# Optimization experiments

Measured on AMD Instinct MI355X. Metric: run time of the kernel, lower is better.

The kernel has to match this reference:

```python
"""Hybrid autoregressive decoder trunk, DEPTH layers.

Each layer runs three sub-layers, each pre-normalised with RMSNorm and added to the residual stream:
  1. a parallel head-group mixer. One combined input projection is partitioned among three head groups:
     forgetting attention (FoX), stick-breaking attention and mLSTM matrix memory. The group outputs are
     concatenated and passed through one output projection.
  2. 4-head cross-attention into the fixed memory tokens `mem`.
  3. a dense SwiGLU FFN.
A final RMSNorm is applied after the last layer.

Inputs:  x (BATCH, SEQ, D_MODEL), mem (BATCH, MEM_LEN, D_MODEL), per-layer parameters stacked on a leading DEPTH axis.
Output:  (BATCH, SEQ, D_MODEL).
"""
import jax, jax.numpy as jnp
from jax import lax

D_MODEL = 1024
BATCH = 8
SEQ = 2048
DEPTH = 2

HEAD_DIM = 64
FOX_HEADS = 6
SB_HEADS = 4
ML_HEADS = 6
D_FOX = FOX_HEADS * HEAD_DIM
D_SB = SB_HEADS * HEAD_DIM
D_ML = ML_HEADS * HEAD_DIM
D_MIX = D_FOX + D_SB + D_ML
N_IN = 3 * D_FOX + FOX_HEADS + 3 * D_SB + 4 * D_ML + 2 * ML_HEADS
BLOCK_Q = 128
ML_CHUNK = 128
CONV_WIDTH = 4
MEM_LEN = 256
X_HEADS = 4
X_HEAD_DIM = 128
D_X = X_HEADS * X_HEAD_DIM
D_FF = -(-8 * D_MODEL // (3 * 256)) * 256
RMS_EPS = 1e-6


def rms_norm(x, w):
    xf = x.astype(jnp.float32)
    y = xf * lax.rsqrt(jnp.mean(xf * xf, axis=-1, keepdims=True) + RMS_EPS)
    return (y * w.astype(jnp.float32)).astype(x.dtype)


def split_columns(u, sizes):
    idx, acc = [], 0
    for s in sizes[:-1]:
        acc += s
        idx.append(acc)
    return jnp.split(u, idx, axis=-1)


def heads(t, n_heads):
    return t.reshape(t.shape[0], t.shape[1], n_heads, HEAD_DIM)


def query_blocks(t):
    b, s = t.shape[:2]
    return jnp.moveaxis(t.reshape((b, s // BLOCK_Q, BLOCK_Q) + t.shape[2:]), 1, 0)


def unblock(o):
    o = jnp.moveaxis(o, 0, 1)
    return o.reshape((o.shape[0], o.shape[1] * o.shape[2]) + o.shape[3:])


def fox_attention(q, k, v, log_f):
    """Forgetting attention. q,k,v: (B,S,H,Dh); log_f: (B,S,H) float32 log forget gates.
    logit[t,s] = q_t.k_s/sqrt(d) + sum_{s<j<=t} log f_j, causal s<=t."""
    s_len = q.shape[1]
    c = lax.cumsum(log_f, axis=1)
    c_k = jnp.transpose(c, (0, 2, 1))
    kpos = jnp.arange(s_len)
    scale = HEAD_DIM ** -0.5

    def block(args):
        qb, cb, start = args
        qpos = start + jnp.arange(BLOCK_Q)
        logits = jnp.einsum('bqhd,bkhd->bhqk', qb, k).astype(jnp.float32) * scale
        logits = logits + jnp.transpose(cb, (0, 2, 1))[..., None] - c_k[:, :, None, :]
        logits = jnp.where(kpos[None, :] <= qpos[:, None], logits, -jnp.inf)
        p = jax.nn.softmax(logits, axis=-1).astype(v.dtype)
        return jnp.einsum('bhqk,bkhd->bqhd', p, v)

    starts = jnp.arange(s_len // BLOCK_Q, dtype=jnp.int32) * BLOCK_Q
    return unblock(lax.map(block, (query_blocks(q), query_blocks(c), starts)))


def stick_breaking_attention(q, k, v):
    """Stick-breaking attention, strictly causal. q,k,v: (B,S,H,Dh).
    z = q_t.k_s/sqrt(d), A[t,s] = sigmoid(z_ts) * prod_{s<j<t} (1 - sigmoid(z_tj)), s<t."""
    s_len = q.shape[1]
    kpos = jnp.arange(s_len)
    scale = HEAD_DIM ** -0.5

    def block(args):
        qb, start = args
        qpos = start + jnp.arange(BLOCK_Q)
        z = jnp.einsum('bqhd,bkhd->bhqk', qb, k).astype(jnp.float32) * scale
        valid = kpos[None, :] < qpos[:, None]
        log_keep = jnp.where(valid, jax.nn.log_sigmoid(-z), 0.0)
        suffix = lax.cumsum(log_keep, axis=3, reverse=True) - log_keep
        a = jnp.where(valid, jnp.exp(jax.nn.log_sigmoid(z) + suffix), 0.0).astype(v.dtype)
        return jnp.einsum('bhqk,bkhd->bqhd', a, v)

    starts = jnp.arange(s_len // BLOCK_Q, dtype=jnp.int32) * BLOCK_Q
    return unblock(lax.map(block, (query_blocks(q), starts)))


def mlstm_chunkwise(q, k, v, i_pre, f_pre):
    """mLSTM matrix memory in chunkwise-parallel form with running-max stabiliser.
    q,k,v: (B,S,H,Dh); i_pre, f_pre: (B,S,H) gate pre-activations (exp input gate, sigmoid forget gate).
    C_t = f_t C_{t-1} + i_t v_t k_t^T, n_t = f_t n_{t-1} + i_t k_t, h_t = C_t q_t / max(|n_t.q_t|, 1).
    Returns (B,S,H,Dh) float32."""
    b_sz, s_len, n_h, dh = q.shape
    nc = s_len // ML_CHUNK

    def to_chunks(t):
        t = t.astype(jnp.float32).reshape((b_sz, nc, ML_CHUNK, n_h) + t.shape[3:])
        return jnp.moveaxis(jnp.moveaxis(t, 3, 2), 1, 0)

    qc = to_chunks(q)
    kc = to_chunks(k) * (dh ** -0.5)
    vc = to_chunks(v)
    ic = to_chunks(i_pre)
    lfc = jax.nn.log_sigmoid(to_chunks(f_pre))
    tri = jnp.arange(ML_CHUNK)[:, None] >= jnp.arange(ML_CHUNK)[None, :]

    def body(carry, inp):
        c_st, n_st, m_st = carry
        qx, kx, vx, ix, lfx = inp
        b = lax.cumsum(lfx, axis=2)
        g = b[..., -1]
        dlog = jnp.where(tri, b[..., :, None] - b[..., None, :] + ix[..., None, :], -jnp.inf)
        inter = b + m_st[..., None]
        m_t = jnp.maximum(inter, jnp.max(dlog, axis=-1))
        d = jnp.exp(dlog - m_t[..., None])
        sc = jnp.einsum('bhtd,bhsd->bhts', qx, kx) * d
        w_inter = jnp.exp(inter - m_t)
        num = jnp.einsum('bhts,bhsd->bhtd', sc, vx) + w_inter[..., None] * jnp.einsum('bhtk,bhkv->bhtv', qx, c_st)
        den = jnp.sum(sc, axis=-1) + w_inter * jnp.einsum('bhtk,bhk->bht', qx, n_st)
        h = num / jnp.maximum(jnp.abs(den), jnp.exp(-m_t))[..., None]
        src = g[..., None] - b + ix
        m_new = jnp.maximum(g + m_st, jnp.max(src, axis=-1))
        decay = jnp.exp(g + m_st - m_new)
        w = jnp.exp(src - m_new[..., None])
        c_new = decay[..., None, None] * c_st + jnp.einsum('bhs,bhsk,bhsv->bhkv', w, kx, vx)
        n_new = decay[..., None] * n_st + jnp.einsum('bhs,bhsk->bhk', w, kx)
        return (c_new, n_new, m_new), h

    init = (jnp.zeros((b_sz, n_h, dh, dh), jnp.float32),
            jnp.zeros((b_sz, n_h, dh), jnp.float32),
            jnp.zeros((b_sz, n_h), jnp.float32))
    _, h = lax.scan(body, init, (qc, kc, vc, ic, lfc))
    h = jnp.moveaxis(jnp.moveaxis(h, 0, 1), 2, 3)
    return h.reshape(b_sz, s_len, n_h, dh)


def causal_depthwise_conv(x, w):
    return lax.conv_general_dilated(
        x, w.astype(x.dtype)[:, None, :], window_strides=(1,), padding=[(CONV_WIDTH - 1, 0)],
        dimension_numbers=('NWC', 'WIO', 'NWC'), feature_group_count=x.shape[-1])


def hybrid_mixer(xn, w_in, fox_f_b, ml_conv_w, ml_i_b, ml_f_b, ml_norm_w, w_out):
    b_sz, s_len, _ = xn.shape
    u = xn @ w_in
    (fox_q, fox_k, fox_v, fox_f, sb_q, sb_k, sb_v,
     ml_qk, ml_v, ml_o, ml_i, ml_f) = split_columns(
        u, [D_FOX, D_FOX, D_FOX, FOX_HEADS, D_SB, D_SB, D_SB, 2 * D_ML, D_ML, D_ML, ML_HEADS, ML_HEADS])

    fox_log_f = jax.nn.log_sigmoid((fox_f + fox_f_b).astype(jnp.float32))
    y_fox = fox_attention(heads(fox_q, FOX_HEADS), heads(fox_k, FOX_HEADS), heads(fox_v, FOX_HEADS), fox_log_f)

    y_sb = stick_breaking_attention(heads(sb_q, SB_HEADS), heads(sb_k, SB_HEADS), heads(sb_v, SB_HEADS))

    qk = jax.nn.silu(causal_depthwise_conv(ml_qk, ml_conv_w))
    ml_q, ml_k = jnp.split(qk, 2, axis=-1)
    h_ml = mlstm_chunkwise(heads(ml_q, ML_HEADS), heads(ml_k, ML_HEADS), heads(ml_v, ML_HEADS),
                           ml_i + ml_i_b, ml_f + ml_f_b)
    h_ml = h_ml * lax.rsqrt(jnp.mean(h_ml * h_ml, axis=-1, keepdims=True) + RMS_EPS)
    h_ml = h_ml * ml_norm_w.astype(jnp.float32).reshape(ML_HEADS, HEAD_DIM)
    y_ml = (jax.nn.sigmoid(ml_o.astype(jnp.float32)).reshape(b_sz, s_len, ML_HEADS, HEAD_DIM) * h_ml).astype(xn.dtype)

    y = jnp.concatenate([y_fox.reshape(b_sz, s_len, D_FOX),
                         y_sb.reshape(b_sz, s_len, D_SB),
                         y_ml.reshape(b_sz, s_len, D_ML)], axis=-1)
    return y @ w_out


def memory_cross_attention(hn, mem_n, wx_q, wx_kv, wx_o):
    b_sz, s_len, _ = hn.shape
    q = (hn @ wx_q).reshape(b_sz, s_len, X_HEADS, X_HEAD_DIM)
    k, v = jnp.split(mem_n @ wx_kv, 2, axis=-1)
    k = k.reshape(b_sz, -1, X_HEADS, X_HEAD_DIM)
    v = v.reshape(b_sz, -1, X_HEADS, X_HEAD_DIM)
    logits = jnp.einsum('bshd,bmhd->bhsm', q, k).astype(jnp.float32) * (X_HEAD_DIM ** -0.5)
    p = jax.nn.softmax(logits, axis=-1).astype(v.dtype)
    o = jnp.einsum('bhsm,bmhd->bshd', p, v).reshape(b_sz, s_len, D_X)
    return o @ wx_o


def swiglu_ffn(hn, w_gate, w_up, w_down):
    return (jax.nn.silu(hn @ w_gate) * (hn @ w_up)) @ w_down


def setup_inputs(seed: int = 0) -> dict:
    key = jax.random.key(seed)
    ks = jax.random.split(key, 24)

    def normal(k, shape, scale):
        return jax.random.normal(k, shape, jnp.float32) * scale

    def gain(k, shape):
        return 1.0 + 0.02 * jax.random.normal(k, shape, jnp.float32)

    fox_f_b = jnp.linspace(1.0, 4.0, FOX_HEADS, dtype=jnp.float32)[None, :] + normal(ks[3], (DEPTH, FOX_HEADS), 0.1)
    ml_f_b = jnp.linspace(3.0, 6.0, ML_HEADS, dtype=jnp.float32)[None, :] + normal(ks[6], (DEPTH, ML_HEADS), 0.1)
    return {
        "x": normal(ks[0], (BATCH, SEQ, D_MODEL), 1.0),
        "mem": normal(ks[1], (BATCH, MEM_LEN, D_MODEL), 1.0),
        "norm_mix_w": gain(ks[2], (DEPTH, D_MODEL)),
        "w_in": normal(ks[4], (DEPTH, D_MODEL, N_IN), D_MODEL ** -0.5),
        "fox_f_b": fox_f_b,
        "ml_conv_w": normal(ks[5], (DEPTH, CONV_WIDTH, 2 * D_ML), CONV_WIDTH ** -0.5),
        "ml_i_b": normal(ks[7], (DEPTH, ML_HEADS), 0.1),
        "ml_f_b": ml_f_b,
        "ml_norm_w": gain(ks[8], (DEPTH, D_ML)),
        "w_out": normal(ks[9], (DEPTH, D_MIX, D_MODEL), D_MIX ** -0.5),
        "norm_x_w": gain(ks[10], (DEPTH, D_MODEL)),
        "mem_norm_w": gain(ks[11], (DEPTH, D_MODEL)),
        "wx_q": normal(ks[12], (DEPTH, D_MODEL, D_X), D_MODEL ** -0.5),
        "wx_kv": normal(ks[13], (DEPTH, D_MODEL, 2 * D_X), D_MODEL ** -0.5),
        "wx_o": normal(ks[14], (DEPTH, D_X, D_MODEL), D_X ** -0.5),
        "norm_ffn_w": gain(ks[15], (DEPTH, D_MODEL)),
        "w_gate": normal(ks[16], (DEPTH, D_MODEL, D_FF), D_MODEL ** -0.5),
        "w_up": normal(ks[17], (DEPTH, D_MODEL, D_FF), D_MODEL ** -0.5),
        "w_down": normal(ks[18], (DEPTH, D_FF, D_MODEL), D_FF ** -0.5),
        "final_norm_w": gain(ks[19], (D_MODEL,)),
    }


def reference(x, mem, norm_mix_w, w_in, fox_f_b, ml_conv_w, ml_i_b, ml_f_b, ml_norm_w, w_out,
              norm_x_w, mem_norm_w, wx_q, wx_kv, wx_o, norm_ffn_w, w_gate, w_up, w_down, final_norm_w):
    h = x
    for l in range(DEPTH):
        xn = rms_norm(h, norm_mix_w[l])
        h = h + hybrid_mixer(xn, w_in[l], fox_f_b[l], ml_conv_w[l], ml_i_b[l], ml_f_b[l], ml_norm_w[l], w_out[l])
        hn = rms_norm(h, norm_x_w[l])
        mn = rms_norm(mem, mem_norm_w[l])
        h = h + memory_cross_attention(hn, mn, wx_q[l], wx_kv[l], wx_o[l])
        hn = rms_norm(h, norm_ffn_w[l])
        h = h + swiglu_ffn(hn, w_gate[l], w_up[l], w_down[l])
    return rms_norm(h, final_norm_w)
```

## Files before the change

### kernel.hip

```cpp
#include <hip/hip_runtime.h>
#include <hip/hip_cooperative_groups.h>
#include <cstdio>
#include <cstdint>
#include <cmath>
namespace cg = cooperative_groups;
namespace pg8 {
#define PG8_LAS __attribute__((address_space(3)))
typedef unsigned short bf16_t;
typedef short bf16x8 __attribute__((ext_vector_type(8)));
typedef float f32x4 __attribute__((ext_vector_type(4)));
typedef unsigned u32x4 __attribute__((ext_vector_type(4)));
constexpr int BM = 256, BK = 64, HALF = 128, HTB = HALF * BK * 2  , STAGE_BYTES = 8 * HTB, NXCD = 8, WGM = 4;

__host__ __device__ __forceinline__ int lds_byte(int r, int c) { const int st = (r >> 4) * 2 + (c >> 5), rr = r & 15, cc = c & 31, ob = rr * 64 + cc * 2; return st * 1024 + (ob ^ (((ob >> 9) & 1) << 5)); }
__host__ __device__ __forceinline__ void stage_rc(int b, int& R, int& C) { const int st = b / 1024, sb = b % 1024, swz = sb ^ (((sb >> 9) & 1) << 5); R = (st >> 1) * 16 + swz / 64; C = (st & 1) * 32 + (swz % 64) / 2; }
__host__ __device__ __forceinline__ int perm32(int rho) { const int n = rho >> 4, i = rho & 15; return 8 * (i >> 2) + 4 * n + (i & 3); }

struct Unit { int pm, pn; };
struct Gemm { const bf16_t* A; const bf16_t* Bt; int M, N, K; };

struct StaticOrder {
    int nM, nN, nwg, G, c;
    __host__ __device__ void init(int M, int N, int G_, int c_) { nM = M / BM; nN = N / BM; nwg = nM * nN; G = G_; c = c_; }
    __host__ __device__ bool next(int i, Unit& u) const {
// ... 366 lines not shown
    const int bhf = item >> 3, seg = item & 7, b = bhf / 6, h = bhf % 6;
    const float fb = foxb[h];
    const bf16* p = u + ((size_t)b * S + seg * 256 + 4 * lane) * NU + 3456 + h;
    const float L2E = 1.4426950408889634f;
    float l0 = L2E * log_sigmoid_f(bf2f(p[0]) + fb), l1 = L2E * log_sigmoid_f(bf2f(p[NU]) + fb), l2 = L2E * log_sigmoid_f(bf2f(p[2 * NU]) + fb), l3 = L2E * log_sigmoid_f(bf2f(p[3 * NU]) + fb);
    l1 += l0; l2 += l1; l3 += l2;
    float inc = l3;
#pragma unroll
    for (int o = 1; o < 64; o <<= 1) { const float v = __shfl_up(inc, o, 64); if (lane >= o) inc += v; }
    const float ex = inc - l3;
    { float* d = cl + (size_t)bhf * S + seg * 256 + 4 * lane; st_wt64(d, ex + l0, ex + l1); st_wt64(d + 2, ex + l2, ex + l3); }
    if (lane == 63) st_wt32(tot + bhf * 8 + seg, inc);
}
constexpr int PV64 = 144;
__device__ __forceinline__ void attn_mfma_item(const bf16* u, bf16* y, const float* cl, const float* tot, LAS unsigned char* wl, int item, int lane) {
    const int bh = item % 80, qb = 63 - item / 80;
    const bool fox = bh < 48;
    int b, h, qoff, koff, voff, yoff;
    if (fox) { b = bh / 6; h = bh % 6; qoff = h * 64; koff = 384 + h * 64; voff = 768 + h * 64; yoff = h * 64; }
    else { const int rr = bh - 48; b = rr / 4; h = rr % 4; qoff = 1152 + h * 64; koff = 1408 + h * 64; voff = 1664 + h * 64; yoff = 384 + h * 64; }
    const int r = lane & 31, hi = lane >> 5;
    const char* ubc = (const char*)(u + (size_t)b * S * NU);
    const int t = qb * 32 + r;
    const float* clh = cl + (size_t)(fox ? bh : 0) * S;
    s16x8 Qf[4];
    { const unsigned qo = (unsigned)(t * NU + qoff + 8 * hi) * 2u;
#pragma unroll
      for (int d0 = 0; d0 < 4; ++d0) Qf[d0] = *(const s16x8*)(ubc + qo + 32 * d0);
      if (!fox) {
          const float qs = -0.125f * 1.4426950408889634f;
#pragma unroll
          for (int d0 = 0; d0 < 4; ++d0) { const v4u w = __builtin_bit_cast(v4u, Qf[d0]);
              Qf[d0] = pack8(lo_f(w.x) * qs, hi_f(w.x) * qs, lo_f(w.y) * qs, hi_f(w.y) * qs, lo_f(w.z) * qs, hi_f(w.z) * qs, lo_f(w.w) * qs, hi_f(w.w) * qs); } } }
    f32x16 O0, O1;
#pragma unroll
    for (int i = 0; i < 16; ++i) { O0[i] = 0.f; O1[i] = 0.f; }
    float mrun = -1e30f, lsum = 0.f, Rsb = 1.f, Doff = 0.f;
    const float clt = fox ? clh[t] : 0.f;
    LAS float* gl = (LAS float*)(wl + 4608);
    const int trbase = (4 * hi + ((lane >> 2) & 3)) * PV64 + (16 * ((lane >> 4) & 1) + 4 * (lane & 3)) * 2;
    const unsigned lane_off = (unsigned)((lane >> 3) * NU + 8 * (lane & 7)) * 2u;
    v4u kn[4], vn[4]; float gn = 0.f;
    { const char* tb = ubc + (size_t)(qb * 32) * NU * 2;
#pragma unroll
      for (int i = 0; i < 4; ++i) { kn[i] = *(const v4u*)(tb + (size_t)(8 * i * NU + koff) * 2 + lane_off); vn[i] = *(const v4u*)(tb + (size_t)(8 * i * NU + voff) * 2 + lane_off); }
      if (fox) gn = clh[qb * 32 + r]; }
    LAS unsigned char* kl = wl + 4736;
    const int kfoff = r * PV64 + 16 * hi;
    const float SC2 = 0.125f * 1.4426950408889634f;
    { LAS unsigned char* z = wl + 9344 + (lane >> 3) * PV64 + 16 * (lane & 7);
#pragma unroll
      for (int i = 0; i < 4; ++i) *(LAS v4u*)(z + 8 * i * PV64) = (v4u){0u, 0u, 0u, 0u}; }
    s16x8 Pp0 = {0, 0, 0, 0, 0, 0, 0, 0}, Pp1 = {0, 0, 0, 0, 0, 0, 0, 0};
    for (int jt = qb; jt >= 0; --jt) {
        const bool diag = (jt == qb);
        const int vcur = ((qb - jt) & 1) ? 9344 : 0, vprev = 9344 - vcur;
        { LAS unsigned char* dk = kl + (lane >> 3) * PV64 + 16 * (lane & 7); LAS unsigned char* dv = wl + vcur + (lane >> 3) * PV64 + 16 * (lane & 7);
#pragma unroll
          for (int i = 0; i < 4; ++i) { *(LAS v4u*)(dk + 8 * i * PV64) = kn[i]; *(LAS v4u*)(dv + 8 * i * PV64) = vn[i]; } }
        if (fox) gl[r] = -gn;
        if (jt > 0) { const char* tb = ubc + (size_t)((jt - 1) * 32) * NU * 2;
#pragma unroll
          for (int i = 0; i < 4; ++i) { kn[i] = *(const v4u*)(tb + (size_t)(8 * i * NU + koff) * 2 + lane_off); vn[i] = *(const v4u*)(tb + (size_t)(8 * i * NU + voff) * 2 + lane_off); }
          if (fox) gn = clh[(jt - 1) * 32 + r]; }
        s16x8 Kf[4];
#pragma unroll
        for (int d0 = 0; d0 < 4; ++d0) Kf[d0] = *(LAS const s16x8*)(kl + kfoff + 32 * d0);
        LAS const unsigned char* vb = wl + vprev + trbase;
        const s16x8 V00 = cat8(tr_read(vb), tr_read(vb + 8 * PV64)), V01 = cat8(tr_read(vb + 16 * PV64), tr_read(vb + 24 * PV64));
        const s16x8 V10 = cat8(tr_read(vb + 64), tr_read(vb + 8 * PV64 + 64)), V11 = cat8(tr_read(vb + 16 * PV64 + 64), tr_read(vb + 24 * PV64 + 64));
        f32x16 Sx;
#pragma unroll
        for (int i = 0; i < 16; ++i) Sx[i] = 0.f;
        Sx = MFMA32(Kf[0], Qf[0], Sx); O0 = MFMA32(V00, Pp0, O0);
        Sx = MFMA32(Kf[1], Qf[1], Sx); O1 = MFMA32(V10, Pp0, O1);
        Sx = MFMA32(Kf[2], Qf[2], Sx); O0 = MFMA32(V01, Pp1, O0);
        Sx = MFMA32(Kf[3], Qf[3], Sx); O1 = MFMA32(V11, Pp1, O1);
        float P[16];
        if (fox) {
            const float off = clt + Doff;
            float tmax = -1e30f;
#pragma unroll
            for (int g = 0; g < 4; ++g) { const f32x4 ncs = *(LAS const f32x4*)(gl + 8 * g + 4 * hi);
#pragma unroll
                for (int e = 0; e < 4; ++e) P[4 * g + e] = fmaf(SC2, Sx[4 * g + e], ncs[e]); }
            if (diag) {
#pragma unroll
                for (int i = 0; i < 16; ++i) { const int sl = 8 * (i >> 2) + 4 * hi + (i & 3); if (sl > r) P[i] = -1e30f; } }
#pragma unroll
            for (int i = 0; i < 16; ++i) tmax = fmaxf(tmax, P[i]);
            tmax = xh_max(tmax) + off;
            if (__any(tmax > mrun)) {
                const float mnew = fmaxf(mrun, tmax), alpha = __builtin_amdgcn_exp2f(mrun - mnew); lsum *= alpha; mrun = mnew;
#pragma unroll
                for (int i = 0; i < 16; ++i) { O0[i] *= alpha; O1[i] *= alpha; } }
            const float msh = mrun - off; float ps = 0.f;
#pragma unroll
            for (int i = 0; i < 16; ++i) { P[i] = __builtin_amdgcn_exp2f(P[i] - msh); ps += P[i]; }
            lsum += ps;
            if (jt > 0 && ((jt - 1) >> 3) != (jt >> 3)) Doff += tot[bh * 8 + ((jt - 1) >> 3)];
        } else {
            float kp[16], gs[4], go[4]; float T = 1.f;
#pragma unroll
            for (int i = 0; i < 16; ++i) { const float ee = __builtin_amdgcn_exp2f(Sx[i]); const float sig = __builtin_amdgcn_rcpf(1.0f + ee); P[i] = sig; kp[i] = 1.0f - sig; }
            if (diag) {
#pragma unroll
                for (int i = 0; i < 16; ++i) { const int sl = 8 * (i >> 2) + 4 * hi + (i & 3); if (sl >= r) { P[i] = 0.f; kp[i] = 1.f; } } }
#pragma unroll
            for (int g = 0; g < 4; ++g) { gs[g] = (kp[4 * g] * kp[4 * g + 1]) * (kp[4 * g + 2] * kp[4 * g + 3]); T *= gs[g]; }
#pragma unroll
            for (int g = 0; g < 4; ++g) go[g] = xh_other(gs[g]);
            float above = Rsb;
#pragma unroll
            for (int g = 3; g >= 0; --g) {
                float suf = hi == 0 ? above * go[g] : above;
#pragma unroll
                for (int e = 3; e >= 0; --e) { const float a = P[4 * g + e] * suf; suf *= kp[4 * g + e]; P[4 * g + e] = a; }
                above *= gs[g] * go[g];
            }
            Rsb *= xh_prod(T);
        }
        Pp0 = pack8(P[0], P[1], P[2], P[3], P[4], P[5], P[6], P[7]); Pp1 = pack8(P[8], P[9], P[10], P[11], P[12], P[13], P[14], P[15]);
    }
    { LAS const unsigned char* vb = wl + ((qb & 1) ? 9344 : 0) + trbase;
      const s16x8 V00 = cat8(tr_read(vb), tr_read(vb + 8 * PV64)), V01 = cat8(tr_read(vb + 16 * PV64), tr_read(vb + 24 * PV64));
      const s16x8 V10 = cat8(tr_read(vb + 64), tr_read(vb + 8 * PV64 + 64)), V11 = cat8(tr_read(vb + 16 * PV64 + 64), tr_read(vb + 24 * PV64 + 64));
      O0 = MFMA32(V00, Pp0, O0); O1 = MFMA32(V10, Pp0, O1); O0 = MFMA32(V01, Pp1, O0); O1 = MFMA32(V11, Pp1, O1); }
    float inv = 1.0f;
    if (fox) { lsum = xh_sum(lsum); inv = __builtin_amdgcn_rcpf(lsum); }
    char* yb0 = (char*)(y + (size_t)b * S * D); const unsigned yo = (unsigned)(t * D + yoff + 4 * hi) * 2u;
#pragma unroll
    for (int g = 0; g < 4; ++g) {
        unsigned long long w0 = (unsigned long long)cvtpk(O0[4 * g] * inv, O0[4 * g + 1] * inv) | ((unsigned long long)cvtpk(O0[4 * g + 2] * inv, O0[4 * g + 3] * inv) << 32);
        unsigned long long w1 = (unsigned long long)cvtpk(O1[4 * g] * inv, O1[4 * g + 1] * inv) | ((unsigned long long)cvtpk(O1[4 * g + 2] * inv, O1[4 * g + 3] * inv) << 32);
        *(unsigned long long*)(yb0 + yo + 16 * g) = w0; *(unsigned long long*)(yb0 + yo + 64 + 16 * g) = w1; }
}
constexpr int PV128 = 272;
__device__ __forceinline__ void xattn_mfma_item(const bf16* qx, const bf16* kv, bf16* ox, LAS unsigned char* wl, int item, int lane) {
    const int head = item & 3, qblk = item >> 2;
    const int r = lane & 31, hi = lane >> 5;
    const int token = qblk * 32 + r, b = (qblk * 32) / S;
    s16x8 Qf[8];
    { const char* qb_ = (const char*)qx; const unsigned qo = (unsigned)(token * DX + head * 128 + 8 * hi) * 2u;
#pragma unroll
      for (int d0 = 0; d0 < 8; ++d0) Qf[d0] = *(const s16x8*)(qb_ + qo + 32 * d0); }
    f32x16 O[4];
#pragma unroll
    for (int k = 0; k < 4; ++k)
#pragma unroll
        for (int i = 0; i < 16; ++i) O[k][i] = 0.f;
    float mrun = -1e30f, lsum = 0.f;
    const int trbase = (4 * hi + ((lane >> 2) & 3)) * PV128 + (16 * ((lane >> 4) & 1) + 4 * (lane & 3)) * 2;
    const char* kvc = (const char*)(kv + (size_t)b * MEML * 1024);
    const unsigned kfo = (unsigned)(r * 1024 + head * 128 + 8 * hi) * 2u;
    const unsigned vlo = (unsigned)((lane >> 4) * 1024 + 512 + head * 128 + 8 * (lane & 15)) * 2u;
    s16x8 Kn[8]; v4u vn[8];
#pragma unroll
    for (int d0 = 0; d0 < 8; ++d0) Kn[d0] = *(const s16x8*)(kvc + kfo + 32 * d0);
#pragma unroll
    for (int i = 0; i < 8; ++i) vn[i] = *(const v4u*)(kvc + vlo + (size_t)(4 * i) * 2048);
    const float SCX = 0.08838834764831845f * 1.4426950408889634f;
    for (int jt = 0; jt < 8; ++jt) {
        f32x16 Sx;
#pragma unroll
        for (int i = 0; i < 16; ++i) Sx[i] = 0.f;
#pragma unroll
        for (int d0 = 0; d0 < 8; ++d0) Sx = MFMA32(Kn[d0], Qf[d0], Sx);
        { LAS unsigned char* dst = wl + (lane >> 4) * PV128 + 16 * (lane & 15);
#pragma unroll
          for (int i = 0; i < 8; ++i) *(LAS v4u*)(dst + 4 * i * PV128) = vn[i]; }
        if (jt < 7) { const char* tb = kvc + (size_t)((jt + 1) * 32) * 2048;
#pragma unroll
            for (int d0 = 0; d0 < 8; ++d0) Kn[d0] = *(const s16x8*)(tb + kfo + 32 * d0);
#pragma unroll
            for (int i = 0; i < 8; ++i) vn[i] = *(const v4u*)(tb + vlo + (size_t)(4 * i) * 2048); }
        float P[16]; float tmax = -1e30f;
#pragma unroll
// ... 36 lines not shown
    const float ibh = ib[h], fbh = fbias[h];
    f32x16 X[2][2];
#pragma unroll
    for (int a = 0; a < 2; ++a)
#pragma unroll
        for (int bb = 0; bb < 2; ++bb)
#pragma unroll
            for (int i = 0; i < 16; ++i) X[a][bb][i] = 0.f;
    float nk = 0.f, Gsum = 0.f;
    if (OUT) {
        float dec = 1.f;
        for (int cp = c - 1; cp >= 0; --cp) {
            const float* s0 = scratch + (size_t)(bh * 16 + cp) * ML_ITEM_F;
            f32x16 v0[4];
#pragma unroll
            for (int blk = 0; blk < 4; ++blk) v0[blk] = *(const f32x16*)(s0 + blk * 1024 + lane * 16);
            const float n0 = s0[4096 + lane], g0 = s0[4160];
#pragma unroll
            for (int blk = 0; blk < 4; ++blk) X[blk >> 1][blk & 1] += v0[blk] * dec;
            nk += dec * n0;
            dec *= __expf(g0);
        }
    }
    nl[lane] = nk;
    const int trP = (4 * hi + ((lane >> 2) & 3)) * 144 + (16 * ((lane >> 4) & 1) + 4 * (lane & 3)) * 2;
    const int trN = (8 * hi + ((lane >> 2) & 3)) * 144 + (16 * ((lane >> 4) & 1) + 4 * (lane & 3)) * 2;
    for (int j = 0; j < 4; ++j) {
        const int t0 = c * 128 + j * 32, t = t0 + r;
        const bf16* trow = ub + (size_t)t * NU;
        const unsigned short gfr = trow[3468 + h], gir = trow[3462 + h];
        v4u vv[4], rk[5], rq[5];
        { const bf16* vrow = ub + (size_t)(t0 + (lane >> 3)) * NU + 2688 + 64 * h + 8 * (lane & 7);
#pragma unroll
          for (int i = 0; i < 4; ++i) vv[i] = *(const v4u*)(vrow + (size_t)(8 * i) * NU); }
#pragma unroll
        for (int i = 0; i < 5; ++i) { const int p = lane + 64 * i, row = p >> 3, ch8 = p & 7, tt = t0 - 3 + row; const bool ok = (p < 280) && (tt >= 0);
            const bf16* src = ub + (size_t)(ok ? tt : 0) * NU + 1920 + 64 * h + 8 * ch8;
            rk[i] = ok ? *(const v4u*)(src + 384) : (v4u){0u, 0u, 0u, 0u};
            if (OUT) rq[i] = ok ? *(const v4u*)(src) : (v4u){0u, 0u, 0u, 0u}; }
#pragma unroll
        for (int i = 0; i < 5; ++i) { const int p = lane + 64 * i, row = p >> 3, ch8 = p & 7;
            if (p < 280) { *(LAS v4u*)(wl + ML_RAWK + row * 144 + 16 * ch8) = rk[i]; if (OUT) *(LAS v4u*)(wl + ML_RAWQ + row * 144 + 16 * ch8) = rq[i]; } }
        { LAS unsigned char* dst = wl + ML_V + (lane >> 3) * 144 + 16 * (lane & 7);
#pragma unroll
          for (int i = 0; i < 4; ++i) *(LAS v4u*)(dst + 8 * i * 144) = vv[i]; }
        float bl = log_sigmoid_f(bf2f(gfr) + fbh); const float ii = bf2f(gir) + ibh;
#pragma unroll
        for (int o = 1; o < 32; o <<= 1) { const float v = __shfl_up(bl, o, 32); if (r >= o) bl += v; }
        const float g = __shfl(bl, 31, 32), es = ii - bl;
        eb[r] = es; Gsum += g;
        s16x8 Kf[4], Qf[4]; float dq = 0.f;
#pragma unroll
        for (int part = (OUT ? 0 : 1); part < 2; ++part) {
            LAS const unsigned char* raw = wl + (part ? ML_RAWK : ML_RAWQ);
#pragma unroll
            for (int f = 0; f < 4; ++f) { float vals[8];
#pragma unroll
                for (int e = 0; e < 2; ++e) { const int ch = 16 * f + 8 * e + 4 * hi; float a0 = 0.f, a1 = 0.f, a2 = 0.f, a3 = 0.f;
#pragma unroll
                    for (int tap = 0; tap < 4; ++tap) { const unsigned long long xw = *(LAS const unsigned long long*)(raw + (r + tap) * 144 + ch * 2);
                        const f32x4 w = *(LAS const f32x4*)(cw + tap * 128 + part * 64 + ch); const unsigned x0 = (unsigned)xw, x1 = (unsigned)(xw >> 32);
                        a0 += w[0] * lo_f(x0); a1 += w[1] * hi_f(x0); a2 += w[2] * lo_f(x1); a3 += w[3] * hi_f(x1); }
                    const float sc = part ? 0.125f : 1.0f;
                    vals[4 * e + 0] = a0 * sc * __builtin_amdgcn_rcpf(1.0f + __expf(-a0)); vals[4 * e + 1] = a1 * sc * __builtin_amdgcn_rcpf(1.0f + __expf(-a1));
                    vals[4 * e + 2] = a2 * sc * __builtin_amdgcn_rcpf(1.0f + __expf(-a2)); vals[4 * e + 3] = a3 * sc * __builtin_amdgcn_rcpf(1.0f + __expf(-a3));
                    if (OUT && part == 0) { const f32x4 n4 = *(LAS const f32x4*)(nl + ch); dq += vals[4 * e] * n4[0] + vals[4 * e + 1] * n4[1] + vals[4 * e + 2] * n4[2] + vals[4 * e + 3] * n4[3]; } }
                const s16x8 fr = pack8(vals[0], vals[1], vals[2], vals[3], vals[4], vals[5], vals[6], vals[7]);
                if (part) Kf[f] = fr; else Qf[f] = fr; }
        }
        if (OUT) {
            f32x16 Sx;
#pragma unroll
            for (int i = 0; i < 16; ++i) Sx[i] = 0.f;
#pragma unroll
            for (int f = 0; f < 4; ++f) Sx = MFMA32(Kf[f], Qf[f], Sx);
            float P[16]; float den = 0.f;
#pragma unroll
            for (int g4 = 0; g4 < 4; ++g4) { const f32x4 e4 = *(LAS const f32x4*)(eb + 8 * g4 + 4 * hi);
#pragma unroll
                for (int e = 0; e < 4; ++e) { const int sl = 8 * g4 + 4 * hi + e; const float d = (sl <= r) ? __expf(bl + e4[e]) : 0.f; P[4 * g4 + e] = Sx[4 * g4 + e] * d; den += P[4 * g4 + e]; } }
            den = xh_sum(den); dq = xh_sum(dq);
            const float ebt = __expf(bl);
            const float inv = 1.0f / fmaxf(fabsf(den + ebt * dq), 1.0f);
            const s16x8 Pf0 = pack8(P[0], P[1], P[2], P[3], P[4], P[5], P[6], P[7]), Pf1 = pack8(P[8], P[9], P[10], P[11], P[12], P[13], P[14], P[15]);
            unsigned long long ow[8];
#pragma unroll
            for (int vb = 0; vb < 2; ++vb)
#pragma unroll
                for (int g4 = 0; g4 < 4; ++g4) ow[4 * vb + g4] = *(const unsigned long long*)(trow + 3072 + 64 * h + 32 * vb + 8 * g4 + 4 * hi);
            f32x16 H[2]; float ms = 0.f;
#pragma unroll
            for (int vb = 0; vb < 2; ++vb) {
                LAS const unsigned char* vp = wl + ML_V + trP + 64 * vb;
                f32x16 Zi, Zx;
#pragma unroll
                for (int i = 0; i < 16; ++i) { Zi[i] = 0.f; Zx[i] = 0.f; }
                Zi = MFMA32(cat8(tr_read(vp), tr_read(vp + 8 * 144)), Pf0, Zi); Zi = MFMA32(cat8(tr_read(vp + 16 * 144), tr_read(vp + 24 * 144)), Pf1, Zi);
#pragma unroll
                for (int kb = 0; kb < 2; ++kb)
#pragma unroll
                    for (int sp = 0; sp < 2; ++sp) { const f32x16& xx = X[kb][vb];
                        const s16x8 xa = pack8(xx[8 * sp], xx[8 * sp + 1], xx[8 * sp + 2], xx[8 * sp + 3], xx[8 * sp + 4], xx[8 * sp + 5], xx[8 * sp + 6], xx[8 * sp + 7]);
                        Zx = MFMA32(xa, Qf[2 * kb + sp], Zx); }
#pragma unroll
                for (int i = 0; i < 16; ++i) { const float hv = (Zi[i] + ebt * Zx[i]) * inv; H[vb][i] = hv; ms += hv * hv; }
            }
            ms = xh_sum(ms);
            const float rs = rsqrtf(ms * (1.0f / 64.0f) + 1e-6f);
            bf16* yrow = y + ((size_t)b * S + t) * D + 640 + 64 * h;
#pragma unroll
            for (int vb = 0; vb < 2; ++vb)
#pragma unroll
                for (int g4 = 0; g4 < 4; ++g4) { const int v = 32 * vb + 8 * g4 + 4 * hi;
                    const unsigned o0 = (unsigned)ow[4 * vb + g4], o1 = (unsigned)(ow[4 * vb + g4] >> 32);
                    const f32x4 w4 = *(LAS const f32x4*)(nwl + v);
                    const float y0 = H[vb][4 * g4] * rs * w4[0] * sigmoid_f(lo_f(o0)), y1 = H[vb][4 * g4 + 1] * rs * w4[1] * sigmoid_f(hi_f(o0));
                    const float y2 = H[vb][4 * g4 + 2] * rs * w4[2] * sigmoid_f(lo_f(o1)), y3 = H[vb][4 * g4 + 3] * rs * w4[3] * sigmoid_f(hi_f(o1));
                    *(unsigned long long*)(yrow + v) = (unsigned long long)cvtpk(y0, y1) | ((unsigned long long)cvtpk(y2, y3) << 32); }
        }
        { const float wsc = __expf(g + es), eg = __expf(g);
#pragma unroll
// ... 62 lines not shown
        for (int m = gw; m < MROWS; m += NGW) row_to_bf16_ssq(mem + (size_t)m * D, memb + (size_t)m * D, ssqm + (size_t)m * 16, lane);
        { float* prm = (float*)(ws + WS_PRM);
          for (int i = bx * 512 + tid; i < 2 * 8192 + 1024; i += G * 512) {
              float v = 0.f;
              if (i >= 2 * 8192) v = a.in[19][i - 2 * 8192];
              else { const int l = i >> 13, o = i & 8191;
                  if (o < 6) v = a.in[4][l * 6 + o]; else if (o >= 8 && o < 14) v = a.in[6][l * 6 + o - 8]; else if (o >= 16 && o < 22) v = a.in[7][l * 6 + o - 16];
                  else if (o >= 64 && o < 448) v = a.in[8][l * 384 + o - 64]; else if (o >= 512 && o < 3584) v = a.in[5][l * 3072 + o - 512]; }
              prm[i] = v; } }
    }
#define XBAR() do { XcdBarrier xb_; xb_.bar = (unsigned*)(ws + WS_BAR); xb_.x = xb_xcc_id(); xb_.st = (volatile LAS unsigned*)(L + LDS_BARST); xcd_barrier(xb_); } while (0)
    { unsigned char* ws = a.ws; XBAR(); }
    for (int ph = 0; ph < 16; ++ph) {
        const int l = ph >> 3, k = ph & 7;
        size_t zoff = 0; asm volatile("" : "+s"(zoff)); unsigned char* ws = a.ws + zoff;
        const unsigned char* wl = ws + WS_W + (size_t)l * W_LAYER;
        float* ssq = (float*)(ws + WS_SSQP); float* ssqm = (float*)(ws + WS_SSQP + 7 * MiB);
        bf16* ub = (bf16*)(ws + WS_U); bf16* actb = (bf16*)(ws + WS_U); bf16* yb = (bf16*)(ws + WS_Y); bf16* qxb = (bf16*)(ws + WS_QX); bf16* oxb = (bf16*)(ws + WS_OX);
        bf16* hb = (bf16*)(ws + WS_HB); bf16* memb = (bf16*)(ws + WS_MEMB); bf16* kvb = (bf16*)(ws + WS_KV);
        int tid_p = threadIdx.x; asm volatile("" : "+v"(tid_p)); const int lane = tid_p & 63, wave = __builtin_amdgcn_readfirstlane(tid_p >> 6), gw = bx * 8 + wave;
        if (k == 0 || k == 3) {
            const int j0 = (ph == 0) ? 0 : 2;
            for (int j = j0; j < 3; ++j) {
                pg8::Gemm g; pg8::EpiScaleBf16 E; int off = 0;
                if (j < 2) { g = pg8::Gemm{memb, (const bf16*)(ws + WS_W + (size_t)j * W_LAYER + OW_XKV), MROWS, 1024, 1024}; E = pg8::EpiScaleBf16{kvb + (size_t)j * MROWS * 1024, 1024, ssqm}; off = 128 + 32 * j; }
                else if (k == 0) { g = pg8::Gemm{hb, (const bf16*)(wl + OW_IN), M, NU, 1024}; E = pg8::EpiScaleBf16{ub, NU, ssq + (size_t)(3 * l) * M * 16}; }
                else { g = pg8::Gemm{hb, (const bf16*)(wl + OW_XQ), M, DX, 1024}; E = pg8::EpiScaleBf16{qxb, DX, ssq + (size_t)(3 * l + 1) * M * 16}; }
                pg8::OffsetOrder Sc; Sc.init(g.M, g.N, G, bx, off);
                GEMM_PHASE(pg8::EpiScaleBf16, pg8::OffsetOrder, g, Sc, E);
            }
        } else if (k == 2 || k == 5 || k == 7) {
            pg8::Gemm g; pg8::EpiResid E;
            if (k == 2) { g = pg8::Gemm{yb, (const bf16*)(wl + OW_OUT), M, 1024, 1024}; E = pg8::EpiResid{hb, ssq + (size_t)(3 * l + 1) * M * 16}; }
            else if (k == 5) { g = pg8::Gemm{oxb, (const bf16*)(wl + OW_XO), M, 1024, DX}; E = pg8::EpiResid{hb, ssq + (size_t)(3 * l + 2) * M * 16}; }
            else { g = pg8::Gemm{actb, (const bf16*)(wl + OW_DN), M, 1024, DFF}; E = pg8::EpiResid{hb, ssq + (size_t)(3 * l + 3) * M * 16}; }
            pg8::StaticOrder Sc; Sc.init(g.M, g.N, G, bx);
            GEMM_PHASE(pg8::EpiResid, pg8::StaticOrder, g, Sc, E);
        } else if (k == 6) {
            pg8::Gemm g{hb, (const bf16*)(wl + OW_GU), M, 2 * DFF, 1024}; pg8::StaticOrder Sc; Sc.init(M, 2 * DFF, G, bx);
            pg8::EpiSwiglu E{actb, DFF, ssq + (size_t)(3 * l + 2) * M * 16};
            GEMM_PHASE(pg8::EpiSwiglu, pg8::StaticOrder, g, Sc, E);
        } else if (k == 1) {
            const float* prm = (const float*)(ws + WS_PRM) + l * 8192;
            float* mscr = out;
            float* fcl = out + 14 * MiB / 4; float* ftot = out + 15 * MiB / 4;
            const int xcd0 = (int)(xb_xcc_id() & 7u); unsigned okmask = 0u;
            for (int qi = 0; qi < 8; ++qi) {
            const int xcd = (xcd0 + qi) & 7;
            unsigned* ctr = (unsigned*)(ws + WS_BAR + 14336) + 16 * (l * 8 + xcd); unsigned* done = (unsigned*)(ws + WS_BAR + 15360) + 16 * (l * 8 + xcd);
            for (;;) {
                int it = 0; if (lane == 0) it = (int)atomicAdd(ctr, 1u); it = __builtin_amdgcn_readfirstlane(it);
                if (it >= 874) break;
                if (it < 138) {
                    if (it < 90) mlstm_item<false>(ub, yb, mscr, prm + 512, prm + 8, prm + 16, prm + 64, L + wave * ML_WSTRIDE, xcd + 8 * (it / 15), it % 15, lane);
                    else { const int ci = it - 90; fox_cumsum_item(ub, prm, fcl, ftot, (xcd + 8 * (ci >> 3)) * 8 + (ci & 7), lane); }
                    asm volatile("s_waitcnt vmcnt(0)" ::: "memory");
                    if (lane == 0) atomicAdd(done, 1u);
                } else {
                    if (it >= 394 && !((okmask >> xcd) & 1u)) { unsigned sp = 0u;
                        while (__hip_atomic_load(done, __ATOMIC_RELAXED, __HIP_MEMORY_SCOPE_AGENT) < 138u) { __builtin_amdgcn_s_sleep(4); if (++sp > (1u << 21)) break; }
                        __builtin_amdgcn_fence(__ATOMIC_ACQUIRE, "agent"); okmask |= 1u << xcd; }
                    if (it >= 394 && it < 490) { const int ci = it - 394; mlstm_item<true>(ub, yb, mscr, prm + 512, prm + 8, prm + 16, prm + 64, L + wave * ML_WSTRIDE, xcd + 8 * (ci >> 4), 15 - (ci & 15), lane); }
                    else { int aitem; if (it < 394) { const int ai = it - 138; aitem = (ai >> 2) * 80 + 48 + xcd + 8 * (ai & 3); } else { const int ai = it - 490; aitem = (ai / 6) * 80 + xcd + 8 * (ai % 6); }
                        attn_mfma_item(ub, yb, fcl, ftot, L + wave * ML_WSTRIDE, aitem, lane); }
                }
            }
            }
        } else {
            for (int it = gw; it < 2048; it += NGW) xattn_mfma_item(qxb, kvb + (size_t)l * MROWS * 1024, oxb, L + wave * 16384, it, lane);
        }
        XBAR();
    }
    {
        int tid_f = threadIdx.x; asm volatile("" : "+v"(tid_f)); const int lane = tid_f & 63, gw = bx * 8 + __builtin_amdgcn_readfirstlane(tid_f >> 6);
        const float* fw = (const float*)(a.ws + WS_PRM) + 2 * 8192; const float* sq = (const float*)(a.ws + WS_SSQP) + (size_t)6 * M * 16;
        const bf16* hbf = (const bf16*)(a.ws + WS_HB);
        for (int m = gw; m < M; m += NGW) {
            float sm = 0.f; { const f32x4* qp = (const f32x4*)(sq + (size_t)m * 16); const f32x4 q0 = qp[0], q1 = qp[1], q2 = qp[2], q3 = qp[3];
              sm = ((((q0[0] + q0[1]) + (q0[2] + q0[3])) + ((q1[0] + q1[1]) + (q1[2] + q1[3]))) + (((q2[0] + q2[1]) + (q2[2] + q2[3])) + ((q3[0] + q3[1]) + (q3[2] + q3[3])))); }
            const float rs = rsqrtf(sm * (1.0f / 1024.0f) + 1e-6f);
            const unsigned long long* hp = (const unsigned long long*)(hbf + (size_t)m * D) + lane; f32x4* rp = (f32x4*)(out + (size_t)m * D) + lane; const f32x4* wp = (const f32x4*)fw + lane;
#pragma unroll
            for (int j = 0; j < 4; ++j) { const unsigned long long hw = hp[64 * j]; const unsigned h0 = (unsigned)hw, h1 = (unsigned)(hw >> 32); const f32x4 w = wp[64 * j];
                f32x4 v = {lo_f(h0), hi_f(h0), lo_f(h1), hi_f(h1)}; v = v * rs * w; rp[64 * j] = v; }
        }
    }
}

extern "C" void kernel_launch(void* const* d_in, const int* in_sizes, int n_in, void* d_out, int out_size, void* d_ws, size_t ws_size, hipStream_t stream) {
    static int grid = 0;
    if (grid == 0) {
        if (n_in != 20 || out_size != M * D || ws_size < WS_END) { fprintf(stderr, "kernel_launch: unexpected shapes (n_in %d out %d ws %zu)\n", n_in, out_size, ws_size); grid = -1; return; }
        int dev = 0, cus = 0, per_cu = 0;
        hipGetDevice(&dev); hipDeviceGetAttribute(&cus, hipDeviceAttributeMultiprocessorCount, dev);
        if (hipFuncSetAttribute((const void*)mega_fwd, hipFuncAttributeMaxDynamicSharedMemorySize, LDS_BYTES) != hipSuccess) { fprintf(stderr, "kernel_launch: hipFuncSetAttribute failed\n"); grid = -1; return; }
        if (hipOccupancyMaxActiveBlocksPerMultiprocessor(&per_cu, (const void*)mega_fwd, 512, LDS_BYTES) != hipSuccess || per_cu < 1) { fprintf(stderr, "kernel_launch: occupancy query says %d\n", per_cu); (void)hipGetLastError(); per_cu = 1; }
        grid = cus * per_cu;
    }
    if (grid < 0) return;
    Args a{};
    for (int i = 0; i < 20; ++i) a.in[i] = (const float*)d_in[i];
    a.out = (float*)d_out; a.ws = (unsigned char*)d_ws;
    if (hipMemsetAsync((char*)d_ws + WS_BAR, 0, BAR_BYTES, stream) != hipSuccess) { fprintf(stderr, "kernel_launch: memset of the barrier words failed\n"); return; }
    void* args[] = {&a};
    hipError_t e = hipLaunchCooperativeKernel((const void*)mega_fwd, dim3(grid), dim3(512), args, LDS_BYTES, stream);
    if (e != hipSuccess) fprintf(stderr, "kernel_launch: cooperative launch failed: %s (grid %d)\n", hipGetErrorString(e), grid);
}
```

Measured before the change: 1.485 ms.

## Split mixer dependency counters, early-exit saturated stick-breaking, simplify mLSTM conv

The mixer work queue now uses two completion counters, one for FoX cumsum items and one for mLSTM chunk states. FoX attention items wait only on the cumsum counter and are scheduled earlier, and mLSTM output items wait only on the chunk-state counter. This cuts stall time where attention waited on unrelated mLSTM work. Stick-breaking attention now exits its key loop once the remaining break mass is exactly zero across the wave. The mLSTM causal depthwise conv is restructured so each lane computes one channel over all rows, writing activations back to LDS before fragment loads. This reuses inputs across taps but adds extra LDS round trips.

```diff
diff --git a/kernel.hip b/kernel.hip
--- a/kernel.hip
+++ b/kernel.hip
@@ -442,9 +442,10 @@
 #pragma unroll
       for (int i = 0; i < 4; ++i) *(LAS v4u*)(z + 8 * i * PV64) = (v4u){0u, 0u, 0u, 0u}; }
     s16x8 Pp0 = {0, 0, 0, 0, 0, 0, 0, 0}, Pp1 = {0, 0, 0, 0, 0, 0, 0, 0};
+    int vlast = 0;
     for (int jt = qb; jt >= 0; --jt) {
         const bool diag = (jt == qb);
-        const int vcur = ((qb - jt) & 1) ? 9344 : 0, vprev = 9344 - vcur;
+        const int vcur = ((qb - jt) & 1) ? 9344 : 0, vprev = 9344 - vcur; vlast = vcur;
         { LAS unsigned char* dk = kl + (lane >> 3) * PV64 + 16 * (lane & 7); LAS unsigned char* dv = wl + vcur + (lane >> 3) * PV64 + 16 * (lane & 7);
 #pragma unroll
           for (int i = 0; i < 4; ++i) { *(LAS v4u*)(dk + 8 * i * PV64) = kn[i]; *(LAS v4u*)(dv + 8 * i * PV64) = vn[i]; } }
@@ -511,8 +512,9 @@
             Rsb *= xh_prod(T);
         }
         Pp0 = pack8(P[0], P[1], P[2], P[3], P[4], P[5], P[6], P[7]); Pp1 = pack8(P[8], P[9], P[10], P[11], P[12], P[13], P[14], P[15]);
-    }
-    { LAS const unsigned char* vb = wl + ((qb & 1) ? 9344 : 0) + trbase;
+        if (!fox && __all(Rsb == 0.0f)) break;
+    }
+    { LAS const unsigned char* vb = wl + vlast + trbase;
       const s16x8 V00 = cat8(tr_read(vb), tr_read(vb + 8 * PV64)), V01 = cat8(tr_read(vb + 16 * PV64), tr_read(vb + 24 * PV64));
       const s16x8 V10 = cat8(tr_read(vb + 64), tr_read(vb + 8 * PV64 + 64)), V11 = cat8(tr_read(vb + 16 * PV64 + 64), tr_read(vb + 24 * PV64 + 64));
       O0 = MFMA32(V00, Pp0, O0); O1 = MFMA32(V10, Pp0, O1); O0 = MFMA32(V01, Pp1, O0); O1 = MFMA32(V11, Pp1, O1); }
@@ -655,21 +657,25 @@
         s16x8 Kf[4], Qf[4]; float dq = 0.f;
 #pragma unroll
         for (int part = (OUT ? 0 : 1); part < 2; ++part) {
-            LAS const unsigned char* raw = wl + (part ? ML_RAWK : ML_RAWQ);
-#pragma unroll
-            for (int f = 0; f < 4; ++f) { float vals[8];
-#pragma unroll
-                for (int e = 0; e < 2; ++e) { const int ch = 16 * f + 8 * e + 4 * hi; float a0 = 0.f, a1 = 0.f, a2 = 0.f, a3 = 0.f;
-#pragma unroll
-                    for (int tap = 0; tap < 4; ++tap) { const unsigned long long xw = *(LAS const unsigned long long*)(raw + (r + tap) * 144 + ch * 2);
-                        const f32x4 w = *(LAS const f32x4*)(cw + tap * 128 + part * 64 + ch); const unsigned x0 = (unsigned)xw, x1 = (unsigned)(xw >> 32);
-                        a0 += w[0] * lo_f(x0); a1 += w[1] * hi_f(x0); a2 += w[2] * lo_f(x1); a3 += w[3] * hi_f(x1); }
-                    const float sc = part ? 0.125f : 1.0f;
-                    vals[4 * e + 0] = a0 * sc * __builtin_amdgcn_rcpf(1.0f + __expf(-a0)); vals[4 * e + 1] = a1 * sc * __builtin_amdgcn_rcpf(1.0f + __expf(-a1));
-                    vals[4 * e + 2] = a2 * sc * __builtin_amdgcn_rcpf(1.0f + __expf(-a2)); vals[4 * e + 3] = a3 * sc * __builtin_amdgcn_rcpf(1.0f + __expf(-a3));
-                    if (OUT && part == 0) { const f32x4 n4 = *(LAS const f32x4*)(nl + ch); dq += vals[4 * e] * n4[0] + vals[4 * e + 1] * n4[1] + vals[4 * e + 2] * n4[2] + vals[4 * e + 3] * n4[3]; } }
-                const s16x8 fr = pack8(vals[0], vals[1], vals[2], vals[3], vals[4], vals[5], vals[6], vals[7]);
-                if (part) Kf[f] = fr; else Qf[f] = fr; }
+            LAS unsigned char* raw = wl + (part ? ML_RAWK : ML_RAWQ);
+            const float w0 = cw[part * 64 + lane], w1 = cw[128 + part * 64 + lane], w2 = cw[256 + part * 64 + lane], w3 = cw[384 + part * 64 + lane];
+            const float sc = part ? 0.125f : 1.0f;
+            float xv[35];
+#pragma unroll
+            for (int i = 0; i < 35; ++i) xv[i] = bf2f(*(LAS const unsigned short*)(raw + i * 144 + 2 * lane));
+#pragma unroll
+            for (int i = 0; i < 16; ++i) {
+                const float a0 = w0 * xv[2 * i] + w1 * xv[2 * i + 1] + w2 * xv[2 * i + 2] + w3 * xv[2 * i + 3];
+                const float a1 = w0 * xv[2 * i + 1] + w1 * xv[2 * i + 2] + w2 * xv[2 * i + 3] + w3 * xv[2 * i + 4];
+                const unsigned pk = cvtpk(a0 * sc * __builtin_amdgcn_rcpf(1.0f + __expf(-a0)), a1 * sc * __builtin_amdgcn_rcpf(1.0f + __expf(-a1)));
+                *(LAS unsigned short*)(raw + (2 * i) * 144 + 2 * lane) = (unsigned short)pk; *(LAS unsigned short*)(raw + (2 * i + 1) * 144 + 2 * lane) = (unsigned short)(pk >> 16); }
+#pragma unroll
+            for (int f = 0; f < 4; ++f) {
+                const unsigned long long p0 = *(LAS const unsigned long long*)(raw + r * 144 + (16 * f + 4 * hi) * 2), p1 = *(LAS const unsigned long long*)(raw + r * 144 + (16 * f + 8 + 4 * hi) * 2);
+                const v4u fw = {(unsigned)p0, (unsigned)(p0 >> 32), (unsigned)p1, (unsigned)(p1 >> 32)};
+                if (part) Kf[f] = __builtin_bit_cast(s16x8, fw); else Qf[f] = __builtin_bit_cast(s16x8, fw);
+                if (OUT && part == 0) { const f32x4 n0 = *(LAS const f32x4*)(nl + 16 * f + 4 * hi), n1 = *(LAS const f32x4*)(nl + 16 * f + 8 + 4 * hi);
+                    dq += (lo_f(fw.x) * n0[0] + hi_f(fw.x) * n0[1]) + (lo_f(fw.y) * n0[2] + hi_f(fw.y) * n0[3]) + (lo_f(fw.z) * n1[0] + hi_f(fw.z) * n1[1]) + (lo_f(fw.w) * n1[2] + hi_f(fw.w) * n1[3]); } }
         }
         if (OUT) {
             f32x16 Sx;
@@ -838,16 +844,20 @@
                 int it = 0; if (lane == 0) it = (int)atomicAdd(ctr, 1u); it = __builtin_amdgcn_readfirstlane(it);
                 if (it >= 874) break;
                 if (it < 138) {
-                    if (it < 90) mlstm_item<false>(ub, yb, mscr, prm + 512, prm + 8, prm + 16, prm + 64, L + wave * ML_WSTRIDE, xcd + 8 * (it / 15), it % 15, lane);
-                    else { const int ci = it - 90; fox_cumsum_item(ub, prm, fcl, ftot, (xcd + 8 * (ci >> 3)) * 8 + (ci & 7), lane); }
+                    if (it >= 48) mlstm_item<false>(ub, yb, mscr, prm + 512, prm + 8, prm + 16, prm + 64, L + wave * ML_WSTRIDE, xcd + 8 * ((it - 48) / 15), (it - 48) % 15, lane);
+                    else fox_cumsum_item(ub, prm, fcl, ftot, (xcd + 8 * (it >> 3)) * 8 + (it & 7), lane);
                     asm volatile("s_waitcnt vmcnt(0)" ::: "memory");
-                    if (lane == 0) atomicAdd(done, 1u);
+                    if (lane == 0) atomicAdd(done + (it >= 48 ? 8 : 0), 1u);
                 } else {
-                    if (it >= 394 && !((okmask >> xcd) & 1u)) { unsigned sp = 0u;
-                        while (__hip_atomic_load(done, __ATOMIC_RELAXED, __HIP_MEMORY_SCOPE_AGENT) < 138u) { __builtin_amdgcn_s_sleep(4); if (++sp > (1u << 21)) break; }
+                    const bool isc = (it >= 266 && it < 362), issb = (it >= 362 && it < 618), isfox = !isc && !issb;
+                    if (isfox && !((okmask >> xcd) & 1u)) { unsigned sp = 0u;
+                        while (__hip_atomic_load(done, __ATOMIC_RELAXED, __HIP_MEMORY_SCOPE_AGENT) < 48u) { __builtin_amdgcn_s_sleep(4); if (++sp > (1u << 21)) break; }
                         __builtin_amdgcn_fence(__ATOMIC_ACQUIRE, "agent"); okmask |= 1u << xcd; }
-                    if (it >= 394 && it < 490) { const int ci = it - 394; mlstm_item<true>(ub, yb, mscr, prm + 512, prm + 8, prm + 16, prm + 64, L + wave * ML_WSTRIDE, xcd + 8 * (ci >> 4), 15 - (ci & 15), lane); }
-                    else { int aitem; if (it < 394) { const int ai = it - 138; aitem = (ai >> 2) * 80 + 48 + xcd + 8 * (ai & 3); } else { const int ai = it - 490; aitem = (ai / 6) * 80 + xcd + 8 * (ai % 6); }
+                    if (isc && !((okmask >> (8 + xcd)) & 1u)) { unsigned sp = 0u;
+                        while (__hip_atomic_load(done + 8, __ATOMIC_RELAXED, __HIP_MEMORY_SCOPE_AGENT) < 90u) { __builtin_amdgcn_s_sleep(4); if (++sp > (1u << 21)) break; }
+                        __builtin_amdgcn_fence(__ATOMIC_ACQUIRE, "agent"); okmask |= 1u << (8 + xcd); }
+                    if (isc) { const int ci = it - 266; mlstm_item<true>(ub, yb, mscr, prm + 512, prm + 8, prm + 16, prm + 64, L + wave * ML_WSTRIDE, xcd + 8 * (ci >> 4), 15 - (ci & 15), lane); }
+                    else { int aitem; if (issb) { const int ai = it - 362; aitem = (ai >> 2) * 80 + 48 + xcd + 8 * (ai & 3); } else { const int ai = (it < 266) ? it - 138 : it - 490; aitem = (ai / 6) * 80 + xcd + 8 * (ai % 6); }
                         attn_mfma_item(ub, yb, fcl, ftot, L + wave * ML_WSTRIDE, aitem, lane); }
                 }
             }
```

New measurement: 1.477 ms. Within noise of the previous version (-0.5%).
